# Optimization experiments

Measured on AMD Instinct MI355X. Metric: run time of the kernel, lower is better.

Reference implementation:

```python
"""Hybrid bidirectional encoder trunk (DEPTH layers), applied with the same weights to two request batches.

Each layer (sandwich RMSNorm around every sub-layer):
  h   = RMSNorm(x)
  z   = h @ w_in                     single combined input projection, columns partitioned as
        [MLA q-latent | MLA kv-latent | MLA shared rope key | dilated q | dilated k | dilated v]
  a   = multi-head latent attention (dense, bidirectional, decoupled rotary key)   (B,S,512)
  b   = dilated sliding-window attention, 3 (window,dilation) branches combined by
        softmax denominators, ALiBi distance penalty                               (B,S,512)
  x  += RMSNorm( concat[RMSNorm(a), RMSNorm(b)] @ w_out )
  x  += RMSNorm( relu(RMSNorm(x) @ w_up)^2 @ w_down )
Inputs : x_prompt (BATCH,SEQ,D_MODEL), x_sample (DEC_BATCH,DEC_SEQ,D_MODEL), per-layer weights stacked on a leading DEPTH axis.
Outputs: (y_prompt (BATCH,SEQ,D_MODEL), y_sample (DEC_BATCH,DEC_SEQ,D_MODEL)).
"""
import math
import jax, jax.numpy as jnp
from jax import lax

D_MODEL = 1024
BATCH = 4
SEQ = 8192
DEPTH = 2
DEC_BATCH = 8
DEC_SEQ = 2048

D_MIX = D_MODEL
MLA_HEADS = 8
MLA_NOPE = 64
MLA_ROPE = 32
MLA_V = 64
Q_LORA = 256
KV_LORA = 128
ROPE_THETA = 10000.0
Q_BLOCK = 128
DIL_HEADS = 8
DIL_HEAD_DIM = 64
DIL_PAIRS = ((128, 1), (512, 4), (2048, 16))
D_FF = 4 * D_MODEL
NORM_EPS = 1e-6
NEG_BIG = -1e30

MLA_OUT = MLA_HEADS * MLA_V
DIL_OUT = DIL_HEADS * DIL_HEAD_DIM
DIL_QKV = DIL_HEADS * DIL_HEAD_DIM
IN_COLS = Q_LORA + KV_LORA + MLA_ROPE + 3 * DIL_QKV


def rms_norm(x, g):
    xf = x.astype(jnp.float32)
    y = xf * lax.rsqrt(jnp.mean(xf * xf, axis=-1, keepdims=True) + NORM_EPS)
    return (y * g.astype(jnp.float32)).astype(x.dtype)


def rope_tables(S, dtype):
    half = MLA_ROPE // 2
    inv_freq = ROPE_THETA ** (-jnp.arange(half, dtype=jnp.float32) / half)
    ang = jnp.arange(S, dtype=jnp.float32)[:, None] * inv_freq[None, :]
    return jnp.cos(ang).astype(dtype), jnp.sin(ang).astype(dtype)


def apply_rope(x, cos, sin):
    half = x.shape[-1] // 2
    x1, x2 = x[..., :half], x[..., half:]
    c = cos[None, :, None, :]
    s = sin[None, :, None, :]
    return jnp.concatenate([x1 * c - x2 * s, x1 * s + x2 * c], axis=-1)


def mla_attention(lat_q, lat_kv, k_rope_raw, g_q_lat, w_uq, g_kv_lat, w_ukv):
    B, S, _ = lat_q.shape
    cos, sin = rope_tables(S, lat_q.dtype)
    q = jnp.einsum('bsr,rhd->bshd', rms_norm(lat_q, g_q_lat), w_uq)
    q = jnp.concatenate([q[..., :MLA_NOPE], apply_rope(q[..., MLA_NOPE:], cos, sin)], axis=-1)
    kv = jnp.einsum('bsr,rhd->bshd', rms_norm(lat_kv, g_kv_lat), w_ukv)
    k_nope, v = kv[..., :MLA_NOPE], kv[..., MLA_NOPE:]
    k_rope = apply_rope(k_rope_raw[:, :, None, :], cos, sin)
    k = jnp.concatenate([k_nope, jnp.broadcast_to(k_rope, (B, S, MLA_HEADS, MLA_ROPE))], axis=-1)
    scale = 1.0 / math.sqrt(MLA_NOPE + MLA_ROPE)
    nq = S // Q_BLOCK
    qb = jnp.moveaxis(q.reshape(B, nq, Q_BLOCK, MLA_HEADS, MLA_NOPE + MLA_ROPE), 1, 0)

    def attend(qblk):
        s = jnp.einsum('bqhd,bkhd->bhqk', qblk, k).astype(jnp.float32) * scale
        p = jax.nn.softmax(s, axis=-1)
        return jnp.einsum('bhqk,bkhd->bqhd', p.astype(v.dtype), v)

    o = lax.map(attend, qb)
    return jnp.moveaxis(o, 0, 1).reshape(B, S, MLA_OUT)


def fold(t, d):
    B, S = t.shape[:2]
    rest = t.shape[2:]
    t = t.reshape((B, S // d, d) + rest)
    t = jnp.moveaxis(t, 2, 1)
    return t.reshape((B * d, S // d) + rest)


def unfold(t, B, d):
    L = t.shape[1]
    rest = t.shape[2:]
    t = t.reshape((B, d, L) + rest)
    t = jnp.moveaxis(t, 1, 2)
    return t.reshape((B, L * d) + rest)


def banded_attention(q, k, v, n, d, slopes):
    Bp, L, H, D = q.shape
    nb = -(-L // n)
    Lp = nb * n
    qp = jnp.pad(q, ((0, 0), (0, Lp - L), (0, 0), (0, 0))).reshape(Bp, nb, n, H, D)
    pad_k = ((0, 0), (n, Lp - L + n), (0, 0), (0, 0))
    kr = jnp.pad(k, pad_k).reshape(Bp, nb + 2, n, H, D)
    vr = jnp.pad(v, pad_k).reshape(Bp, nb + 2, n, H, D)
    kw = jnp.concatenate([kr[:, :-2], kr[:, 1:-1], kr[:, 2:]], axis=2)
    vw = jnp.concatenate([vr[:, :-2], vr[:, 1:-1], vr[:, 2:]], axis=2)
    blk = jnp.arange(nb)[:, None]
    qidx = blk * n + jnp.arange(n)[None, :]
    kidx = blk * n - n + jnp.arange(3 * n)[None, :]
    rel = jnp.abs(kidx[:, None, :] - qidx[:, :, None])
    valid = (rel <= n) & (kidx[:, None, :] >= 0) & (kidx[:, None, :] < L)
    bias = -slopes[:, None, None, None] * (d * rel).astype(jnp.float32)[None]
    bias = jnp.moveaxis(bias, 0, 1)
    s = jnp.einsum('bnqhd,bnkhd->bnhqk', qp, kw).astype(jnp.float32) / math.sqrt(D)
    s = jnp.where(valid[:, None], s + bias[None], NEG_BIG)
    m = jnp.max(s, axis=-1)
    e = jnp.exp(s - m[..., None])
    den = jnp.sum(e, axis=-1)
    o = jnp.einsum('bnhqk,bnkhd->bnqhd', e.astype(v.dtype), vw).astype(jnp.float32)
    den_t = jnp.swapaxes(den, 2, 3)
    o = (o / den_t[..., None]).reshape(Bp, Lp, H, D)[:, :L]
    m_t = jnp.swapaxes(m, 2, 3).reshape(Bp, Lp, H)[:, :L]
    den_t = den_t.reshape(Bp, Lp, H)[:, :L]
    return o, m_t, den_t


def dilated_attention(q, k, v):
    B, S, H, D = q.shape
    slopes = 2.0 ** (-8.0 * (jnp.arange(H, dtype=jnp.float32) + 1.0) / H)
    outs, maxs, dens = [], [], []
    for window, d in DIL_PAIRS:
        n = window // (2 * d)
        o, m, den = banded_attention(fold(q, d), fold(k, d), fold(v, d), n, d, slopes)
        outs.append(unfold(o, B, d))
        maxs.append(unfold(m, B, d))
        dens.append(unfold(den, B, d))
    mx = jnp.stack(maxs)
    w = jnp.stack(dens) * jnp.exp(mx - jnp.max(mx, axis=0, keepdims=True))
    out = jnp.sum(w[..., None] * jnp.stack(outs), axis=0) / jnp.sum(w, axis=0)[..., None]
    return out.astype(q.dtype).reshape(B, S, H * D)


def encoder_layer(x, g_pre_mix, w_in, g_q_lat, w_uq, g_kv_lat, w_ukv, g_out_mla, g_out_dil,
                  w_out, g_post_mix, g_pre_mlp, w_up, w_down, g_post_mlp):
    B, S, _ = x.shape
    z = rms_norm(x, g_pre_mix) @ w_in
    c0 = Q_LORA
    c1 = c0 + KV_LORA
    c2 = c1 + MLA_ROPE
    c3 = c2 + DIL_QKV
    c4 = c3 + DIL_QKV
    a = mla_attention(z[..., :c0], z[..., c0:c1], z[..., c1:c2], g_q_lat, w_uq, g_kv_lat, w_ukv)
    hd = (B, S, DIL_HEADS, DIL_HEAD_DIM)
    b = dilated_attention(z[..., c2:c3].reshape(hd), z[..., c3:c4].reshape(hd), z[..., c4:].reshape(hd))
    mix = jnp.concatenate([rms_norm(a, g_out_mla), rms_norm(b, g_out_dil)], axis=-1) @ w_out
    x = x + rms_norm(mix, g_post_mix)
    u = jnp.square(jax.nn.relu(rms_norm(x, g_pre_mlp) @ w_up))
    return x + rms_norm(u @ w_down, g_post_mlp)


def setup_inputs(seed: int = 0) -> dict:
    key = jax.random.key(seed)
    ks = jax.random.split(key, 20)
    f32 = jnp.float32

    def nrm(k, shape, fan_in):
        return jax.random.normal(k, shape, f32) * (fan_in ** -0.5)

    def gain(k, dim):
        return 1.0 + 0.05 * jax.random.normal(k, (DEPTH, dim), f32)

    return {
        "x_prompt": jax.random.normal(ks[0], (BATCH, SEQ, D_MODEL), f32),
        "x_sample": jax.random.normal(ks[1], (DEC_BATCH, DEC_SEQ, D_MODEL), f32),
        "g_pre_mix": gain(ks[2], D_MODEL),
        "w_in": nrm(ks[3], (DEPTH, D_MODEL, IN_COLS), D_MODEL),
        "g_q_lat": gain(ks[4], Q_LORA),
        "w_uq": nrm(ks[5], (DEPTH, Q_LORA, MLA_HEADS, MLA_NOPE + MLA_ROPE), Q_LORA),
        "g_kv_lat": gain(ks[6], KV_LORA),
        "w_ukv": nrm(ks[7], (DEPTH, KV_LORA, MLA_HEADS, MLA_NOPE + MLA_V), KV_LORA),
        "g_out_mla": gain(ks[8], MLA_OUT),
        "g_out_dil": gain(ks[9], DIL_OUT),
        "w_out": nrm(ks[10], (DEPTH, D_MIX, D_MODEL), D_MIX),
        "g_post_mix": gain(ks[11], D_MODEL),
        "g_pre_mlp": gain(ks[12], D_MODEL),
        "w_up": nrm(ks[13], (DEPTH, D_MODEL, D_FF), D_MODEL),
        "w_down": nrm(ks[14], (DEPTH, D_FF, D_MODEL), D_FF),
        "g_post_mlp": gain(ks[15], D_MODEL),
    }


def reference(x_prompt, x_sample, g_pre_mix, w_in, g_q_lat, w_uq, g_kv_lat, w_ukv, g_out_mla,
              g_out_dil, w_out, g_post_mix, g_pre_mlp, w_up, w_down, g_post_mlp):
    def trunk(x):
        for l in range(DEPTH):
            x = encoder_layer(x, g_pre_mix[l], w_in[l], g_q_lat[l], w_uq[l], g_kv_lat[l], w_ukv[l],
                              g_out_mla[l], g_out_dil[l], w_out[l], g_post_mix[l], g_pre_mlp[l],
                              w_up[l], w_down[l], g_post_mlp[l])
        return x

    y_prompt = trunk(x_prompt)
    y_sample = trunk(x_sample)
    return (y_prompt, y_sample)
```

## Files before the change

### kernel.hip

```cpp
#include <hip/hip_runtime.h>
#include <hip/hip_cooperative_groups.h>
#include <cstdio>
#include <cstdint>
namespace cg = cooperative_groups;

#ifndef MK_MULTI
#define MK_MULTI 0
#endif

typedef unsigned short bf16_t;
typedef short bf16x8 __attribute__((ext_vector_type(8)));
typedef short s16x4 __attribute__((ext_vector_type(4)));
typedef float f32x4 __attribute__((ext_vector_type(4)));
typedef float f32x2 __attribute__((ext_vector_type(2)));
typedef float f32x16 __attribute__((ext_vector_type(16)));
typedef unsigned u32x4 __attribute__((ext_vector_type(4)));
#define LAS __attribute__((address_space(3)))

constexpr int MTOK = 49152, MPROMPT = 32768, DM = 1024, DEPTH = 2, DFF = 4096;
constexpr int NTHREADS = 512;
constexpr int LDS_BYTES = 144 * 1024;
constexpr float EPS = 1e-6f;
constexpr float LOG2E = 1.4426950408889634f;

// ... 363 lines not shown
        PM = fm_ + ((wgid_ % nig_) % gsz_); PN = (wgid_ % nig_) / gsz_; } while (0)
    if constexpr (CONT) {
    if ((int)blockIdx.x < nwg) {
        const int ntile = (nwg - (int)blockIdx.x + (int)gridDim.x - 1) / (int)gridDim.x;
        int pm, pn; TILE_OF((int)blockIdx.x, pm, pn);
        int brow = pm * BM, bcol = pn * BM;
        bf16x8 At[4][2], B0[2][2], B1[2][2];
        STAGE_B(SB(0, 0), bcol, 0); STAGE_A(SA(0, 0), brow, 0); STAGE_B(SB(0, 1), bcol + HALF, 0); STAGE_A(SA(0, 1), brow + HALF, 0);
        if (wr == 1) BAR;
        WAIT_V(4); BAR;
        STAGE_B(SB(1, 0), bcol, 1); STAGE_A(SA(1, 0), brow, 1); STAGE_B(SB(1, 1), bcol + HALF, 1);
        WAIT_V(6); BAR;
#pragma unroll 1
        for (int it = 0; it < ntile; ++it) {
            f32x4 acc[2][2][4][2];
#pragma unroll
            for (int a = 0; a < 2; ++a)
#pragma unroll
                for (int b = 0; b < 2; ++b)
#pragma unroll
                    for (int m = 0; m < 4; ++m)
#pragma unroll
                        for (int n = 0; n < 2; ++n) acc[a][b][m][n] = (f32x4){0.f, 0.f, 0.f, 0.f};
            const bool last_tile = (it + 1 == ntile);
            int pmn = pm, pnn = pn;
            if (!last_tile) TILE_OF((int)blockIdx.x + (it + 1) * (int)gridDim.x, pmn, pnn);
            const int brown = pmn * BM, bcoln = pnn * BM;
            const int tend = last_tile ? nt - 2 : nt;
#pragma unroll 1
            for (int t = 0; t < tend; t += 2) {
                {
                    const bool sw = (t + 2 >= nt);
                    const int br2 = sw ? brown : brow, bc2 = sw ? bcoln : bcol, t2 = sw ? 0 : t + 2;
                    LDB(B0, 0, 0); SCHED; LDA(At, 0, 0); STAGE_A(SA(1, 1), brow + HALF, t + 1);
                    WAIT_L(8); BAR; WAIT_L(0); MMA(0, 0, At, B0); BAR; SCHED;
                    LDB(B1, 0, 1); STAGE_B(SB(0, 0), bc2, t2);
                    BAR; WAIT_L(0); MMA(0, 1, At, B1); BAR;
                    LDA(At, 0, 1); STAGE_A(SA(0, 0), br2, t2);
                    BAR; WAIT_L(0); MMA(1, 0, At, B0); BAR; SCHED;
                    STAGE_B(SB(0, 1), bc2 + HALF, t2);
                    WAIT_V(6); BAR; MMA(1, 1, At, B1); BAR;
                    LDB(B0, 1, 0); SCHED; LDA(At, 1, 0); STAGE_A(SA(0, 1), br2 + HALF, t2);
                    WAIT_L(8); BAR; WAIT_L(0); MMA(0, 0, At, B0); BAR; SCHED;
                    LDB(B1, 1, 1); STAGE_B(SB(1, 0), bc2, t2 + 1);
                    BAR; WAIT_L(0); MMA(0, 1, At, B1); BAR;
                    LDA(At, 1, 1); STAGE_A(SA(1, 0), br2, t2 + 1);
                    BAR; WAIT_L(0); MMA(1, 0, At, B0); BAR; SCHED;
                    STAGE_B(SB(1, 1), bc2 + HALF, t2 + 1);
                    WAIT_V(6); BAR; MMA(1, 1, At, B1); BAR;
                }
            }
            if (last_tile) {
                {
                    { LDB(B0, 0, 0); LDA(At, 0, 0); STAGE_A(SA(1, 1), brow + HALF, nt - 1);
                      BAR; WAIT_L(0); MMA(0, 0, At, B0); BAR;
                      LDB(B1, 0, 1); BAR; WAIT_L(0); MMA(0, 1, At, B1); BAR;
                      LDA(At, 0, 1); WAIT_V(4); BAR; WAIT_L(0); MMA(1, 0, At, B0); MMA(1, 1, At, B1); BAR; }
                    { LDB(B0, 1, 0); LDA(At, 1, 0); WAIT_V(2); BAR; WAIT_L(0); MMA(0, 0, At, B0); BAR;
                      LDB(B1, 1, 1); WAIT_V(0); BAR; WAIT_L(0); MMA(0, 1, At, B1); BAR;
                      LDA(At, 1, 1); BAR; WAIT_L(0); MMA(1, 0, At, B0); MMA(1, 1, At, B1); BAR; }
                }
            }
            gemm_epilogue<EPI, LD>(acc, pm, pn, wid, e);
            pm = pmn; pn = pnn; brow = brown; bcol = bcoln;
        }
        if (wr == 0) BAR;
    }
    } else {
    if ((int)blockIdx.x < nwg) { int pm0_, pn0_; TILE_OF((int)blockIdx.x, pm0_, pn0_); const int brow = pm0_ * BM, bcol = pn0_ * BM;
        STAGE_B(SB(0, 0), bcol, 0); STAGE_A(SA(0, 0), brow, 0); STAGE_B(SB(0, 1), bcol + HALF, 0); STAGE_A(SA(0, 1), brow + HALF, 0); }
    for (int L = blockIdx.x; L < nwg; L += gridDim.x) {
        int pm, pn; TILE_OF(L, pm, pn);
        const int brow = pm * BM, bcol = pn * BM;
        f32x4 acc[2][2][4][2];
#pragma unroll
        for (int a = 0; a < 2; ++a)
#pragma unroll
            for (int b = 0; b < 2; ++b)
#pragma unroll
                for (int m = 0; m < 4; ++m)
#pragma unroll
                    for (int n = 0; n < 2; ++n) acc[a][b][m][n] = (f32x4){0.f, 0.f, 0.f, 0.f};
        bf16x8 At[4][2], B0[2][2], B1[2][2];
        if (wr == 1) BAR;
        WAIT_V(4); BAR;
        STAGE_B(SB(1, 0), bcol, 1); STAGE_A(SA(1, 0), brow, 1); STAGE_B(SB(1, 1), bcol + HALF, 1);
        WAIT_V(6); BAR;
        for (int t = 0; t < nt - 2; t += 2) {
            LDB(B0, 0, 0); SCHED; LDA(At, 0, 0); STAGE_A(SA(1, 1), brow + HALF, t + 1);
            WAIT_L(8); BAR; WAIT_L(0); MMA(0, 0, At, B0); BAR; SCHED;
            LDB(B1, 0, 1); STAGE_B(SB(0, 0), bcol, t + 2);
            BAR; WAIT_L(0); MMA(0, 1, At, B1); BAR;
            LDA(At, 0, 1); STAGE_A(SA(0, 0), brow, t + 2);
            BAR; WAIT_L(0); MMA(1, 0, At, B0); BAR; SCHED;
            STAGE_B(SB(0, 1), bcol + HALF, t + 2);
            WAIT_V(6); BAR; MMA(1, 1, At, B1); BAR;
            LDB(B0, 1, 0); SCHED; LDA(At, 1, 0); STAGE_A(SA(0, 1), brow + HALF, t + 2);
            WAIT_L(8); BAR; WAIT_L(0); MMA(0, 0, At, B0); BAR; SCHED;
            LDB(B1, 1, 1); STAGE_B(SB(1, 0), bcol, t + 3);
            BAR; WAIT_L(0); MMA(0, 1, At, B1); BAR;
            LDA(At, 1, 1); STAGE_A(SA(1, 0), brow, t + 3);
            BAR; WAIT_L(0); MMA(1, 0, At, B0); BAR; SCHED;
            STAGE_B(SB(1, 1), bcol + HALF, t + 3);
            WAIT_V(6); BAR; MMA(1, 1, At, B1); BAR;
        }
        { LDB(B0, 0, 0); LDA(At, 0, 0); STAGE_A(SA(1, 1), brow + HALF, nt - 1);
          BAR; WAIT_L(0); MMA(0, 0, At, B0); BAR;
          LDB(B1, 0, 1); BAR; WAIT_L(0); MMA(0, 1, At, B1); BAR;
          LDA(At, 0, 1); WAIT_V(4); BAR; WAIT_L(0); MMA(1, 0, At, B0); MMA(1, 1, At, B1); BAR; }
        { LDB(B0, 1, 0); LDA(At, 1, 0); WAIT_V(2); BAR; WAIT_L(0); MMA(0, 0, At, B0); BAR;
          LDB(B1, 1, 1); WAIT_V(0); BAR; WAIT_L(0); MMA(0, 1, At, B1); BAR;
          LDA(At, 1, 1); BAR; WAIT_L(0); MMA(1, 0, At, B0); MMA(1, 1, At, B1); BAR; }
        if (wr == 0) BAR;
        { const int Ln = L + (int)gridDim.x;
          if (Ln < nwg) { int pmn, pnn; TILE_OF(Ln, pmn, pnn); const int brn = pmn * BM, bcn = pnn * BM;
              STAGE_B(SB(0, 0), bcn, 0); STAGE_A(SA(0, 0), brn, 0); STAGE_B(SB(0, 1), bcn + HALF, 0); STAGE_A(SA(0, 1), brn + HALF, 0); } }
        gemm_epilogue<EPI, LD>(acc, pm, pn, wid, e);
    }
    }
#undef TILE_OF
#undef SA
#undef SB
#undef STAGE_A
#undef STAGE_B
#undef LDA
#undef LDB
#undef MMA
}

#define KSWZ(row, colB) ((row) * 256 + ((colB) ^ (((row) & 15) << 4)))
#define KSWZ64(row, colB) ((row) * 128 + ((colB) ^ ((((row) >> 1) & 7) << 4)))
#define SBAR() __builtin_amdgcn_sched_barrier(0)
__device__ __forceinline__ int crow(int r, int hi) { return (r & 3) + 8 * (r >> 2) + 4 * hi; }
__device__ __forceinline__ int v_st(int k, int c) { const int kk = (k & ~0xC) | ((k & 4) << 1) | ((k & 8) >> 1); return ((kk >> 3) * 2 + (c >> 5)) * 512 + ((kk & 7) * 32 + (c & 31)) * 2; }
__device__ __forceinline__ int v_rd_base(int lane) { return ((lane & 3) << 3) | (((lane >> 2) & 3) << 6) | (((lane >> 4) & 1) << 5) | (((lane >> 5) & 1) << 8); }
constexpr int v_rd_off(int d0, int ks, int half) { return ((ks * 2 + half) * 2 + d0) * 512; }
template <int OFF> __device__ __forceinline__ s16x4 tr_read(int vb) {
    s16x4 r; asm volatile("ds_read_b64_tr_b16 %0, %1 offset:%2" : "=&v"(r) : "v"(vb), "i"(OFF) : "memory"); return r;
}
template <int D0> __device__ __forceinline__ void pv_one(f32x16& od, int vb, bf16x8 pa0, bf16x8 pa1, bf16x8 pa2, bf16x8 pa3) {
    const s16x4 l0 = tr_read<v_rd_off(D0, 0, 0)>(vb), h0 = tr_read<v_rd_off(D0, 0, 1)>(vb), l1 = tr_read<v_rd_off(D0, 1, 0)>(vb), h1 = tr_read<v_rd_off(D0, 1, 1)>(vb);
    const s16x4 l2 = tr_read<v_rd_off(D0, 2, 0)>(vb), h2 = tr_read<v_rd_off(D0, 2, 1)>(vb), l3 = tr_read<v_rd_off(D0, 3, 0)>(vb), h3 = tr_read<v_rd_off(D0, 3, 1)>(vb);
    asm volatile("s_waitcnt lgkmcnt(0)" ::: "memory"); SBAR();
#define PK(L, H) (bf16x8){L[0], L[1], L[2], L[3], H[0], H[1], H[2], H[3]}
    od = __builtin_amdgcn_mfma_f32_32x32x16_bf16(pa0, PK(l0, h0), od, 0, 0, 0);
    od = __builtin_amdgcn_mfma_f32_32x32x16_bf16(pa1, PK(l1, h1), od, 0, 0, 0);
    od = __builtin_amdgcn_mfma_f32_32x32x16_bf16(pa2, PK(l2, h2), od, 0, 0, 0);
    od = __builtin_amdgcn_mfma_f32_32x32x16_bf16(pa3, PK(l3, h3), od, 0, 0, 0);
#undef PK
}
__device__ __forceinline__ void pv2(f32x16* o, int vb, bf16x8 pa0, bf16x8 pa1, bf16x8 pa2, bf16x8 pa3) {
    pv_one<0>(o[0], vb, pa0, pa1, pa2, pa3); pv_one<1>(o[1], vb, pa0, pa1, pa2, pa3);
}
template <int KS0> __device__ __forceinline__ void pv_half(f32x16* o, int vb, bf16x8 pa, bf16x8 pb) {
    const s16x4 l0 = tr_read<v_rd_off(0, KS0, 0)>(vb), h0 = tr_read<v_rd_off(0, KS0, 1)>(vb), l1 = tr_read<v_rd_off(0, KS0 + 1, 0)>(vb), h1 = tr_read<v_rd_off(0, KS0 + 1, 1)>(vb);
    const s16x4 m0 = tr_read<v_rd_off(1, KS0, 0)>(vb), n0 = tr_read<v_rd_off(1, KS0, 1)>(vb), m1 = tr_read<v_rd_off(1, KS0 + 1, 0)>(vb), n1 = tr_read<v_rd_off(1, KS0 + 1, 1)>(vb);
    asm volatile("s_waitcnt lgkmcnt(0)" ::: "memory"); SBAR();
#define PK(L, H) (bf16x8){L[0], L[1], L[2], L[3], H[0], H[1], H[2], H[3]}
    o[0] = __builtin_amdgcn_mfma_f32_32x32x16_bf16(pa, PK(l0, h0), o[0], 0, 0, 0);
    o[1] = __builtin_amdgcn_mfma_f32_32x32x16_bf16(pa, PK(m0, n0), o[1], 0, 0, 0);
    o[0] = __builtin_amdgcn_mfma_f32_32x32x16_bf16(pb, PK(l1, h1), o[0], 0, 0, 0);
    o[1] = __builtin_amdgcn_mfma_f32_32x32x16_bf16(pb, PK(m1, n1), o[1], 0, 0, 0);
#undef PK
}
#define PK4(P, BASE, OUT) do { unsigned a0 = cvtpk(P[BASE + 0], P[BASE + 1]), a1 = cvtpk(P[BASE + 2], P[BASE + 3]);   \
    unsigned b0 = cvtpk(P[BASE + 4], P[BASE + 5]), b1 = cvtpk(P[BASE + 6], P[BASE + 7]);                              \
    auto r0 = __builtin_amdgcn_permlane32_swap(a0, b0, false, false); auto r1 = __builtin_amdgcn_permlane32_swap(a1, b1, false, false); \
    u32x4 w_ = {r0[0], r1[0], r0[1], r1[1]}; OUT = *reinterpret_cast<bf16x8*>(&w_); } while (0)

constexpr float MLA_SCALE = 0.10206207261596577f;
constexpr float MLA_THR = 8.f;
constexpr int SHM_V = 64 * 64 * 2, SHM_K = 64 * 256;

__device__ __forceinline__ void mla_partialSM(f32x16& p0, f32x16& p1, float& m_reg, float& mn, float& alpha) {
    constexpr float C = MLA_SCALE * LOG2E;
    float pmax = p0[0];
#pragma unroll
    for (int r = 1; r < 16; ++r) pmax = fmaxf(pmax, p0[r]);
#pragma unroll
    for (int r = 0; r < 16; ++r) pmax = fmaxf(pmax, p1[r]);
    { auto rr = __builtin_amdgcn_permlane32_swap(__float_as_uint(pmax), __float_as_uint(pmax), false, false);
      pmax = fmaxf(__uint_as_float(rr[0]), __uint_as_float(rr[1])); }
    if (__builtin_expect(__all(pmax - m_reg <= MLA_THR / MLA_SCALE), 1)) { mn = m_reg; alpha = 1.f; }
    else { mn = fmaxf(m_reg, pmax); alpha = __builtin_amdgcn_exp2f((m_reg - mn) * C); m_reg = mn; }
    const float mnC = -mn * C;
#pragma unroll
    for (int r = 0; r < 16; ++r) p0[r] = fmaf(p0[r], C, mnC);
#pragma unroll
    for (int r = 0; r < 16; ++r) p1[r] = fmaf(p1[r], C, mnC);
#pragma unroll
    for (int r = 0; r < 16; ++r) p0[r] = __builtin_amdgcn_exp2f(p0[r]);
}
__device__ __forceinline__ void mla_finishSM(f32x16& p0, f32x16& p1, float alpha, float& l_reg, bf16x8& pa0, bf16x8& pa1, bf16x8& pa2, bf16x8& pa3) {
#pragma unroll
    for (int r = 0; r < 16; ++r) p1[r] = __builtin_amdgcn_exp2f(p1[r]);
    float ps = 0;
#pragma unroll
    for (int r = 0; r < 16; ++r) ps += p0[r];
#pragma unroll
    for (int r = 0; r < 16; ++r) ps += p1[r];
    { auto rr = __builtin_amdgcn_permlane32_swap(__float_as_uint(ps), __float_as_uint(ps), false, false);
      ps = __uint_as_float(rr[0]) + __uint_as_float(rr[1]); }
    l_reg = l_reg * alpha + ps;
    PK4(p0, 0, pa0); PK4(p0, 8, pa1); PK4(p1, 0, pa2); PK4(p1, 8, pa3);
}
constexpr float MLA_THR2 = 8.f;
template <bool FIRST>
__device__ __forceinline__ void mla_partialSM2(f32x16& p0, f32x16& p1, f32x16& negm, float& alpha) {
    float pmax = p0[0];
#pragma unroll
    for (int r = 1; r < 16; ++r) pmax = fmaxf(pmax, p0[r]);
#pragma unroll
    for (int r = 0; r < 16; ++r) pmax = fmaxf(pmax, p1[r]);
    { auto rr = __builtin_amdgcn_permlane32_swap(__float_as_uint(pmax), __float_as_uint(pmax), false, false);
      pmax = fmaxf(__uint_as_float(rr[0]), __uint_as_float(rr[1])); }
    alpha = 1.f;
    if (FIRST || !__builtin_expect(__all(pmax <= MLA_THR2), 1)) {
        const float delta = FIRST ? pmax : fmaxf(pmax, 0.f);
        if (!FIRST) alpha = __builtin_amdgcn_exp2f(-delta);
        const float nm = negm[0] - delta;
#pragma unroll
        for (int r = 0; r < 16; ++r) { p0[r] -= delta; p1[r] -= delta; negm[r] = nm; }
    }
#pragma unroll
    for (int r = 0; r < 16; ++r) p0[r] = __builtin_amdgcn_exp2f(p0[r]);
}
__device__ __forceinline__ void mla_qkt2(f32x16& p0, f32x16& p1, const f32x16& negm, const char* Ks, const bf16x8* qr, int r32, int hi) {
    p0 = negm; p1 = negm;
#pragma unroll
    for (int d0 = 0; d0 < 6; ++d0) { const int cb = (d0 * 16 + hi * 8) * 2;
        const bf16x8 b0 = *reinterpret_cast<const bf16x8*>(Ks + KSWZ(r32, cb));
        const bf16x8 b1 = *reinterpret_cast<const bf16x8*>(Ks + KSWZ(32 + r32, cb));
        p0 = __builtin_amdgcn_mfma_f32_32x32x16_bf16(b0, qr[d0], p0, 0, 0, 0);
        p1 = __builtin_amdgcn_mfma_f32_32x32x16_bf16(b1, qr[d0], p1, 0, 0, 0); }
}
__device__ __forceinline__ void mla_qkt(f32x16& p0, f32x16& p1, const char* Ks, const bf16x8* qr, int r32, int hi) {
    p0 = f32x16{}; p1 = f32x16{};
#pragma unroll
    for (int d0 = 0; d0 < 6; ++d0) { const int cb = (d0 * 16 + hi * 8) * 2;
        const bf16x8 b0 = *reinterpret_cast<const bf16x8*>(Ks + KSWZ(r32, cb));
        const bf16x8 b1 = *reinterpret_cast<const bf16x8*>(Ks + KSWZ(32 + r32, cb));
        p0 = __builtin_amdgcn_mfma_f32_32x32x16_bf16(b0, qr[d0], p0, 0, 0, 0);
        p1 = __builtin_amdgcn_mfma_f32_32x32x16_bf16(b1, qr[d0], p1, 0, 0, 0); }
}

__device__ __forceinline__ void mla_unit(const bf16_t* __restrict__ Qb, const bf16_t* __restrict__ Kh, const bf16_t* __restrict__ Rh, bf16_t* __restrict__ Ob, int seq, int qpos0, const float* __restrict__ cosT, const float* __restrict__ sinT, char* lds, int p_tid) {
    const int tid = p_tid, wid = tid >> 6, lane = tid & 63, r32 = lane & 31, hi = lane >> 5;
    char* V_lds = lds; char* K_lds = lds + 3 * SHM_V;
    float* wsf = (float*)(lds + 3 * SHM_V + 3 * SHM_K) + wid * 64; float* li_l = wsf; float* al_l = wsf + 32;
    bf16_t* stg = (bf16_t*)(lds + 3 * SHM_V + 3 * SHM_K + 2048) + wid * 2048;
    float l_reg = 0; f32x16 o[2] = {}; f32x16 negm = {}; bf16x8 qr[6];
    const bf16_t* Qw = Qb + (size_t)(wid * 32 + r32) * 768 + hi * 8;
#pragma unroll
    for (int d0 = 0; d0 < 6; ++d0) qr[d0] = *reinterpret_cast<const bf16x8*>(Qw + d0 * 16);
    {
        const int sq = qpos0 + wid * 32 + r32;
        const f32x4 c0 = *(const f32x4*)(cosT + sq * 16 + hi * 8), c1 = *(const f32x4*)(cosT + sq * 16 + hi * 8 + 4);
        const f32x4 s0 = *(const f32x4*)(sinT + sq * 16 + hi * 8), s1 = *(const f32x4*)(sinT + sq * 16 + hi * 8 + 4);
        float a[8], b[8];
#pragma unroll
        for (int j = 0; j < 8; ++j) { const float x1 = bf2f((unsigned short)qr[4][j]), x2 = bf2f((unsigned short)qr[5][j]);
            const float c = j < 4 ? c0[j & 3] : c1[j & 3], s = j < 4 ? s0[j & 3] : s1[j & 3];
            a[j] = x1 * c - x2 * s; b[j] = x1 * s + x2 * c; }
        u32x4 wa = {cvtpk(a[0], a[1]), cvtpk(a[2], a[3]), cvtpk(a[4], a[5]), cvtpk(a[6], a[7])};
        u32x4 wb = {cvtpk(b[0], b[1]), cvtpk(b[2], b[3]), cvtpk(b[4], b[5]), cvtpk(b[6], b[7])};
        qr[4] = *reinterpret_cast<bf16x8*>(&wa); qr[5] = *reinterpret_cast<bf16x8*>(&wb);
    }
    const int skey = tid >> 3, sc = (tid & 7) * 8;
    const int rkey = (tid & 255) >> 2, rc = (tid & 3) * 8;
    const int vst = v_st(skey, sc), kst = KSWZ(skey, sc * 2), rst = KSWZ(rkey, (64 + rc) * 2);
    const int vb0 = (int)(uintptr_t)V_lds + v_rd_base(lane);
    struct { bf16x8 v, k, r; } sr_[1];
#define SLOAD(i, k0) do { const bf16_t* kp_ = Kh + (size_t)((k0) + skey) * 1024 + sc; sr_[i].v = *reinterpret_cast<const bf16x8*>(kp_ + 64); \
        sr_[i].k = *reinterpret_cast<const bf16x8*>(kp_); sr_[i].r = *reinterpret_cast<const bf16x8*>(Rh + (size_t)((k0) + rkey) * 32 + rc); } while (0)
#define SWRITE(b, i) do { *(bf16x8*)(V_lds + (b) * SHM_V + vst) = sr_[i].v; *(bf16x8*)(K_lds + (b) * SHM_K + kst) = sr_[i].k; \
        *(bf16x8*)(K_lds + (b) * SHM_K + rst) = sr_[i].r; } while (0)
#define SWAIT() asm volatile("s_waitcnt vmcnt(0)" ::: "memory")
#define RESC(a) do { if (__any((a) < 1.f)) { if (hi == 0) al_l[r32] = (a); asm volatile("s_waitcnt lgkmcnt(0)" ::: "memory"); \
        _Pragma("unroll") for (int d = 0; d < 2; ++d) _Pragma("unroll") for (int r = 0; r < 16; ++r) o[d][r] *= al_l[crow(r, hi)]; } } while (0)
    f32x16 pA0, pA1, pB0, pB1; float alA, alB; bf16x8 pa0, pa1, pa2, pa3; const int NT = seq / 64;
    SLOAD(0, 0);
    SWAIT(); SWRITE(0, 0); SLOAD(0, 64);
    __syncthreads();
    SWAIT(); SWRITE(1, 0); SLOAD(0, 128);
    mla_qkt2(pA0, pA1, negm, K_lds, qr, r32, hi); mla_partialSM2<true>(pA0, pA1, negm, alA);
    int sp = 0, sc_ = 1, sn = 2;
    for (int j = 1; j + 1 < NT; j += 2) {
        __syncthreads();
        SBAR(); mla_qkt2(pB0, pB1, negm, K_lds + sc_ * SHM_K, qr, r32, hi);
        mla_finishSM(pA0, pA1, alA, l_reg, pa0, pa1, pa2, pa3); SBAR();
        pv2(o, vb0 + sp * SHM_V, pa0, pa1, pa2, pa3); SBAR();
        SWAIT(); SWRITE(sn, 0); if (j + 2 < NT) SLOAD(0, (j + 2) * 64);
        mla_partialSM2<false>(pB0, pB1, negm, alB);
        RESC(alB);
        { const int t_ = sp; sp = sc_; sc_ = sn; sn = t_; }
        __syncthreads();
        SBAR(); mla_qkt2(pA0, pA1, negm, K_lds + sc_ * SHM_K, qr, r32, hi);
        mla_finishSM(pB0, pB1, alB, l_reg, pa0, pa1, pa2, pa3); SBAR();
        pv2(o, vb0 + sp * SHM_V, pa0, pa1, pa2, pa3); SBAR();
        SWAIT(); SWRITE(sn, 0); if (j + 3 < NT) SLOAD(0, (j + 3) * 64);
        mla_partialSM2<false>(pA0, pA1, negm, alA);
        RESC(alA);
        { const int t_ = sp; sp = sc_; sc_ = sn; sn = t_; }
    }
    __syncthreads();
    SBAR(); mla_qkt2(pB0, pB1, negm, K_lds + sc_ * SHM_K, qr, r32, hi);
    mla_finishSM(pA0, pA1, alA, l_reg, pa0, pa1, pa2, pa3); SBAR();
    pv2(o, vb0 + sp * SHM_V, pa0, pa1, pa2, pa3); mla_partialSM2<false>(pB0, pB1, negm, alB);
    RESC(alB);
    mla_finishSM(pB0, pB1, alB, l_reg, pa0, pa1, pa2, pa3); SBAR();
    pv2(o, vb0 + sc_ * SHM_V, pa0, pa1, pa2, pa3);
    if (hi == 0) li_l[r32] = l_reg; asm volatile("s_waitcnt lgkmcnt(0)" ::: "memory");
    float rli[16];
#pragma unroll
    for (int r = 0; r < 16; ++r) rli[r] = __builtin_amdgcn_rcpf(li_l[crow(r, hi)]);
#pragma unroll
    for (int r = 0; r < 16; r += 1) { const int orow = crow(r, hi);
#pragma unroll
        for (int d0 = 0; d0 < 2; ++d0) stg[orow * 64 + d0 * 32 + r32] = (bf16_t)(cvtpk(o[d0][r] * rli[r], 0.f) & 0xffffu); }
    asm volatile("s_waitcnt lgkmcnt(0)" ::: "memory");
    bf16_t* Ow = Ob + (size_t)(wid * 32) * 1024;
#pragma unroll
    for (int i = 0; i < 4; ++i) { const int row = i * 8 + (lane >> 3), ch = lane & 7; const u32x4 v = *(const u32x4*)(stg + row * 64 + ch * 8); *(u32x4*)(Ow + (size_t)row * 1024 + ch * 8) = v; }
    __syncthreads();
#undef SLOAD
#undef SWRITE
#undef SWAIT
}

__device__ __forceinline__ void mla_phase(const Params& p, char* lds, int p_tid) {
    const bf16_t* Q = (const bf16_t*)(p.ws + WS_U + U_Q); const bf16_t* KV = (const bf16_t*)(p.ws + WS_U + U_KV); const bf16_t* KR = (const bf16_t*)(p.ws + WS_U + U_KR);
    bf16_t* H = (bf16_t*)(p.ws + WS_H);
    for (int u = blockIdx.x; u < 1536; u += gridDim.x) {
        int tok0, qb, h, seq;
        if (u < 1024) { const int i = u >> 8, c = u & 255, bh = i * 8 + (c & 7); qb = c >> 3; h = bh & 7; tok0 = (bh >> 3) * 8192; seq = 8192; }
        else { const int u2 = u - 1024, i = u2 >> 8, c = u2 & 255, bh = (i * 8 + (c & 7)) * 4 + (c >> 6); qb = (c >> 3) & 7; h = bh & 7; tok0 = MPROMPT + (bh >> 3) * 2048; seq = 2048; }
        const int q0 = tok0 + qb * 256;
        mla_unit(Q + (size_t)q0 * 768 + h * 96, KV + (size_t)tok0 * 1024 + h * 128, KR + (size_t)tok0 * 32, H + (size_t)q0 * 1024 + h * 64, seq, qb * 256, (const float*)(p.ws + WS_COS), (const float*)(p.ws + WS_SIN), lds, p_tid);
    }
}

__device__ __forceinline__ void dil_qkt(f32x16& p0, f32x16& p1, const char* Ks, const bf16x8* qr, int r32, int hi) {
    p0 = f32x16{}; p1 = f32x16{};
#pragma unroll
    for (int d0 = 0; d0 < 4; ++d0) { const int cb = (d0 * 16 + hi * 8) * 2;
        const bf16x8 b0 = *reinterpret_cast<const bf16x8*>(Ks + KSWZ64(r32, cb));
        const bf16x8 b1 = *reinterpret_cast<const bf16x8*>(Ks + KSWZ64(32 + r32, cb));
        p0 = __builtin_amdgcn_mfma_f32_32x32x16_bf16(b0, qr[d0], p0, 0, 0, 0);
        p1 = __builtin_amdgcn_mfma_f32_32x32x16_bf16(b1, qr[d0], p1, 0, 0, 0); }
}
struct DilU { int tokbase, L, d, rr, h, br, I0; };
__device__ __forceinline__ DilU dil_decode(int u) {
    int seg, b, br, rr, qb, hd;
    if (u < 3072) { seg = 0; const int bh = u / 96; b = bh >> 3; hd = bh & 7; const int rem = u % 96; br = rem >> 5; const int x = rem & 31;
        if (br == 0) { rr = 0; qb = x; } else if (br == 1) { rr = x & 3; qb = x >> 2; } else { rr = x & 15; qb = x >> 4; } }
    else { seg = 1; const int u2 = u - 3072; const int bh = u2 >> 5; b = bh >> 3; hd = bh & 7; const int rem = u2 & 31;
        if (rem < 8) { br = 0; rr = 0; qb = rem; } else if (rem < 16) { br = 1; rr = (rem - 8) & 3; qb = (rem - 8) >> 2; } else { br = 2; rr = rem - 16; qb = 0; } }
    DilU r; r.h = hd; r.br = br; r.rr = rr; r.I0 = qb * 256;
    r.tokbase = seg ? MPROMPT + b * 2048 : b * 8192;
    r.d = br == 0 ? 1 : (br == 1 ? 4 : 16); r.L = (seg ? 2048 : 8192) / r.d;
    return r;
}
__device__ __forceinline__ void dil_phase(const Params& p, char* lds, int p_tid) {
    const bf16_t* ZD = (const bf16_t*)(p.ws + WS_U + U_ZD);
    const int tid = p_tid, wid = tid >> 6, lane = tid & 63, r32 = lane & 31, hi = lane >> 5;
    char* K_lds = lds; char* V_lds = lds + 6 * 8192;
    float* wsf = (float*)(lds + 12 * 8192) + wid * 64; float* li_l = wsf; float* al_l = wsf + 32;
    bf16_t* stg = (bf16_t*)(lds + 12 * 8192 + 2048) + wid * 2048;
    const int skey = tid >> 3, sc = (tid & 7) * 8;
    const int kst = KSWZ64(skey, sc * 2), vst = v_st(skey, sc);
    const int vb0 = (int)(uintptr_t)V_lds + v_rd_base(lane);
#define DIL_LOAD(U) bf16x8 kreg[6], vreg[6], qreg[4]; do { const int KB_ = (U).I0 - 64; \
        _Pragma("unroll") for (int T = 0; T < 6; ++T) { int kf = KB_ + 64 * T + skey; kf = kf < 0 ? 0 : (kf > (U).L - 1 ? (U).L - 1 : kf); \
            const size_t ro = (size_t)((U).tokbase + kf * (U).d + (U).rr) * 64 + sc; \
            kreg[T] = *reinterpret_cast<const bf16x8*>(ZD + (size_t)(8 + (U).h) * MTOK * 64 + ro); vreg[T] = *reinterpret_cast<const bf16x8*>(ZD + (size_t)(16 + (U).h) * MTOK * 64 + ro); } \
        { int qfc = (U).I0 + wid * 32 + r32; qfc = qfc > (U).L - 1 ? (U).L - 1 : qfc; \
          const bf16_t* qp = ZD + (size_t)(U).h * MTOK * 64 + (size_t)((U).tokbase + qfc * (U).d + (U).rr) * 64 + hi * 8; \
          _Pragma("unroll") for (int d0 = 0; d0 < 4; ++d0) qreg[d0] = *reinterpret_cast<const bf16x8*>(qp + d0 * 16); } } while (0)
    for (int u = blockIdx.x; u < 5120; u += gridDim.x) {
        const DilU cur = dil_decode(u);
        bf16x8 qr[4];
        { DIL_LOAD(cur);
#pragma unroll
          for (int T = 0; T < 6; ++T) { *(bf16x8*)(K_lds + T * 8192 + kst) = kreg[T]; *(bf16x8*)(V_lds + T * 8192 + vst) = vreg[T]; }
#pragma unroll
          for (int d0 = 0; d0 < 4; ++d0) qr[d0] = qreg[d0]; }
        __syncthreads();
        const int L = cur.L, d = cur.d, I0 = cur.I0, KB = I0 - 64, h = cur.h, rr = cur.rr, tokbase = cur.tokbase;
        bf16_t* OB = (bf16_t*)(p.ws + WS_U + U_OB) + (size_t)cur.br * MTOK * 512;
        f32x2* ML = (f32x2*)(p.ws + WS_U + U_ML) + (size_t)cur.br * MTOK * 8;
        const int qf = I0 + wid * 32 + r32;
        const bool wv = (I0 + wid * 32) < L;
        const bool edge = (KB < 0) || (KB + 384 > L);
        float m_reg = -1e30f, l_reg = 0.f; f32x16 o[2] = {};
        if (wv) {
            const float nsl = -__builtin_amdgcn_exp2f(-(float)(h + 1)) * (float)d * LOG2E;
            const float kh = (float)(4 * hi);
            const int T0 = wid >> 1;
            f32x16 P[3][2];
#pragma unroll
            for (int tt = 0; tt < 3; ++tt) { P[tt][0] = f32x16{}; P[tt][1] = f32x16{}; }
            const bool odd = (wid & 1) != 0;
#pragma unroll
            for (int d0 = 0; d0 < 4; ++d0) { const int cb = (d0 * 16 + hi * 8) * 2;
                const char* K0 = K_lds + T0 * 8192; const char* K1 = K0 + 8192; const char* K2 = K1 + 8192;
                const bf16x8 b01 = *reinterpret_cast<const bf16x8*>(K0 + KSWZ64(32 + r32, cb));
                const bf16x8 b10 = *reinterpret_cast<const bf16x8*>(K1 + KSWZ64(r32, cb)), b11 = *reinterpret_cast<const bf16x8*>(K1 + KSWZ64(32 + r32, cb));
                const bf16x8 b20 = *reinterpret_cast<const bf16x8*>(K2 + KSWZ64(r32, cb));
                P[0][1] = __builtin_amdgcn_mfma_f32_32x32x16_bf16(b01, qr[d0], P[0][1], 0, 0, 0);
                P[1][0] = __builtin_amdgcn_mfma_f32_32x32x16_bf16(b10, qr[d0], P[1][0], 0, 0, 0);
                P[1][1] = __builtin_amdgcn_mfma_f32_32x32x16_bf16(b11, qr[d0], P[1][1], 0, 0, 0);
                P[2][0] = __builtin_amdgcn_mfma_f32_32x32x16_bf16(b20, qr[d0], P[2][0], 0, 0, 0); }
            if (!odd) {
#pragma unroll
                for (int d0 = 0; d0 < 4; ++d0) { const bf16x8 b00 = *reinterpret_cast<const bf16x8*>(K_lds + T0 * 8192 + KSWZ64(r32, (d0 * 16 + hi * 8) * 2));
                    P[0][0] = __builtin_amdgcn_mfma_f32_32x32x16_bf16(b00, qr[d0], P[0][0], 0, 0, 0); }
            } else {
#pragma unroll
                for (int d0 = 0; d0 < 4; ++d0) { const bf16x8 b21 = *reinterpret_cast<const bf16x8*>(K_lds + (T0 + 2) * 8192 + KSWZ64(32 + r32, (d0 * 16 + hi * 8) * 2));
                    P[2][1] = __builtin_amdgcn_mfma_f32_32x32x16_bf16(b21, qr[d0], P[2][1], 0, 0, 0); }
            }
            float pm0 = -3.0e38f, pm1 = -3.0e38f;
#pragma unroll
            for (int tt = 0; tt < 3; ++tt) {
                const int kbase = KB + 64 * (T0 + tt);
                const float rbh = (float)(kbase - qf) + kh;
                if (!edge) {
#pragma unroll
                    for (int r = 0; r < 16; ++r) {
                        const float c_r = (float)((r & 3) + 8 * (r >> 2));
                        const float a0 = __builtin_fabsf(rbh + c_r), a1 = __builtin_fabsf(rbh + (c_r + 32.f));
                        const float s0 = fmaf(a0, nsl, P[tt][0][r]), s1 = fmaf(a1, nsl, P[tt][1][r]);
                        P[tt][0][r] = (a0 <= 64.f) ? s0 : -1e30f; P[tt][1][r] = (a1 <= 64.f) ? s1 : -1e30f;
                        pm0 = fmaxf(pm0, P[tt][0][r]); pm1 = fmaxf(pm1, P[tt][1][r]);
                    }
                } else {
                    const float klo = (float)(-kbase) - kh, khi_ = (float)(L - kbase) - kh;
#pragma unroll
                    for (int r = 0; r < 16; ++r) {
                        const float c_r = (float)((r & 3) + 8 * (r >> 2));
                        const float a0 = __builtin_fabsf(rbh + c_r), a1 = __builtin_fabsf(rbh + (c_r + 32.f));
                        const float s0 = fmaf(a0, nsl, P[tt][0][r]), s1 = fmaf(a1, nsl, P[tt][1][r]);
                        P[tt][0][r] = ((a0 <= 64.f) && (c_r >= klo) && (c_r < khi_)) ? s0 : -1e30f;
                        P[tt][1][r] = ((a1 <= 64.f) && (c_r + 32.f >= klo) && (c_r + 32.f < khi_)) ? s1 : -1e30f;
                        pm0 = fmaxf(pm0, P[tt][0][r]); pm1 = fmaxf(pm1, P[tt][1][r]);
                    }
                }
            }
            float pmax = fmaxf(pm0, pm1);
            { auto rr2 = __builtin_amdgcn_permlane32_swap(__float_as_uint(pmax), __float_as_uint(pmax), false, false);
              pmax = fmaxf(__uint_as_float(rr2[0]), __uint_as_float(rr2[1])); }
            m_reg = pmax;
            float ps0 = 0.f, ps1 = 0.f;
#pragma unroll
            for (int tt = 0; tt < 3; ++tt)
#pragma unroll
                for (int r = 0; r < 16; ++r) { P[tt][0][r] = __builtin_amdgcn_exp2f(P[tt][0][r] - pmax); P[tt][1][r] = __builtin_amdgcn_exp2f(P[tt][1][r] - pmax); ps0 += P[tt][0][r]; ps1 += P[tt][1][r]; }
            float ps = ps0 + ps1;
            { auto rr2 = __builtin_amdgcn_permlane32_swap(__float_as_uint(ps), __float_as_uint(ps), false, false);
              ps = __uint_as_float(rr2[0]) + __uint_as_float(rr2[1]); }
            l_reg = ps;
#pragma unroll
            for (int tt = 0; tt < 3; ++tt) {
                bf16x8 pa0, pa1, pa2, pa3;
                PK4(P[tt][0], 0, pa0); PK4(P[tt][0], 8, pa1); PK4(P[tt][1], 0, pa2); PK4(P[tt][1], 8, pa3);
                const int vb_ = vb0 + (T0 + tt) * 8192;
                if (tt != 0 || !odd) pv_half<0>(o, vb_, pa0, pa1);
                if (tt != 2 || odd) pv_half<2>(o, vb_, pa2, pa3);
            }
        }
        if (wv) {
            if (hi == 0) { li_l[r32] = l_reg; ML[(size_t)(tokbase + qf * d + rr) * 8 + h] = (f32x2){m_reg, l_reg}; }
            asm volatile("s_waitcnt lgkmcnt(0)" ::: "memory");
            float rli[16];
#pragma unroll
            for (int r = 0; r < 16; ++r) rli[r] = __builtin_amdgcn_rcpf(li_l[crow(r, hi)]);
#pragma unroll
            for (int r = 0; r < 16; ++r) { const int orow = crow(r, hi);
#pragma unroll
                for (int d0 = 0; d0 < 2; ++d0) stg[orow * 64 + d0 * 32 + r32] = (bf16_t)(cvtpk(o[d0][r] * rli[r], 0.f) & 0xffffu); }
            asm volatile("s_waitcnt lgkmcnt(0)" ::: "memory");
#pragma unroll
            for (int i = 0; i < 4; ++i) { const int row = i * 8 + (lane >> 3), ch = lane & 7; const u32x4 v = *(const u32x4*)(stg + row * 64 + ch * 8);
                const int qrow = I0 + wid * 32 + row;
                *(u32x4*)(OB + (size_t)(tokbase + qrow * d + rr) * 512 + h * 64 + ch * 8) = v; }
        }
        __syncthreads();
    }
#undef DIL_LOAD
}
#undef RESC


template <int L>
__device__ __forceinline__ void layer_phase(const Params& p, int s, char* lds, int wave) {
    const int p_tid = phase_tid(wave);
    unsigned char* ws = p.ws;
    bf16_t* H = (bf16_t*)(ws + WS_H); bf16_t* U = (bf16_t*)(ws + WS_U);
    EpiArgs e{}; e.cosT = (const float*)(ws + WS_COS); e.sinT = (const float*)(ws + WS_SIN);
    if (s == 0) {
        e.o0 = (bf16_t*)(ws + WS_U + U_LAT); e.o1 = (bf16_t*)(ws + WS_U + U_ZD);
        gemm_phase<EPI_Z, 2048, 1024, 0>(H, (const bf16_t*)(ws + WS_WIN), e, lds, p_tid);
    } else if (s == 1) {
        latent_pass(p, L, p_tid);
        dil_phase(p, lds, p_tid);
    } else if (s == 2) {
        e.o0 = (bf16_t*)(ws + WS_U + U_Q);
        gemm_phase<EPI_QSCALE, 768, 256, 768>((const bf16_t*)(ws + WS_U + U_LQN), (const bf16_t*)(ws + WS_WUQ), e, lds, p_tid);
        __syncthreads();
        e.o0 = (bf16_t*)(ws + WS_U + U_KV);
        gemm_phase<EPI_PLAIN, 1024, 128, 1024, false>((const bf16_t*)(ws + WS_U + U_LKVN), (const bf16_t*)(ws + WS_WUKV), e, lds, phase_tid(wave));
    } else if (s == 3) {
        mla_phase(p, lds, p_tid);
    } else if (s == 4) {
        combine_pass(p, L, p_tid);
    } else if (s == 5) {
        e.o0 = (bf16_t*)(ws + WS_U + U_MIX);
        gemm_phase<EPI_PLAIN, 1024, 1024, 1024>(H, (const bf16_t*)(ws + WS_WOUT), e, lds, p_tid);
    } else if (s == 6) {
        rowpass(p, L == 0, (const bf16_t*)(ws + WS_U + U_MIX), p.in[11] + L * 1024, p.in[12] + L * 1024, H, p_tid, false);
    } else if (s == 7) {
        e.o0 = U;
        gemm_phase<EPI_RELU2, 4096, 1024, 4096>(H, (const bf16_t*)(ws + WS_WUP), e, lds, p_tid);
    } else if (s == 8) {
        e.o0 = H;
        gemm_phase<EPI_PLAIN, 1024, 4096, 1024>(U, (const bf16_t*)(ws + WS_WDN), e, lds, p_tid);
    } else {
        if (L + 1 < DEPTH) convert_weights(p, L + 1, lds, p_tid);
        rowpass(p, false, H, p.in[15] + L * 1024, (L + 1 < DEPTH) ? p.in[2] + (L + 1) * 1024 : nullptr, H, p_tid, L + 1 == DEPTH);
    }
}

__device__ __forceinline__ void grid_barrier(unsigned* cnt, unsigned target, int p_tid) {
    asm volatile("s_waitcnt vmcnt(0) lgkmcnt(0)" ::: "memory");
    __syncthreads();
    if ((p_tid >> 6) == 0) {
        __builtin_amdgcn_fence(__ATOMIC_RELEASE, "agent");
        asm volatile("s_waitcnt vmcnt(0)" ::: "memory");
        if (p_tid == 0) {
            __hip_atomic_fetch_add(cnt, 1u, __ATOMIC_RELAXED, __HIP_MEMORY_SCOPE_AGENT);
            while (__hip_atomic_load(cnt, __ATOMIC_RELAXED, __HIP_MEMORY_SCOPE_AGENT) < target) __builtin_amdgcn_s_sleep(1);
        }
        __builtin_amdgcn_fence(__ATOMIC_ACQUIRE, "agent");
        asm volatile("s_waitcnt vmcnt(0)" ::: "memory");
    }
    __syncthreads();
}

constexpr int PH_PER_LAYER = 10;
constexpr int NPHASE = 1 + PH_PER_LAYER * DEPTH;

__global__ void __launch_bounds__(NTHREADS) fwd_megakernel(Params p) {
    extern __shared__ __attribute__((aligned(16))) char shm[];
    const int lo = p.ph_lo, hi = p.ph_hi;
    const int wave = __builtin_amdgcn_readfirstlane((int)(threadIdx.x >> 6));
    unsigned* bar_cnt = (unsigned*)(p.ws + WS_BAR);
    if (hi - lo > 1) {
        if (blockIdx.x == 0 && threadIdx.x == 0) __hip_atomic_store(bar_cnt, 0u, __ATOMIC_RELAXED, __HIP_MEMORY_SCOPE_AGENT);
        cg::this_grid().sync();
    }
    const unsigned nblk = gridDim.x;
#ifndef DUP_MASK
#define DUP_MASK 0
#endif
#define PHASE(k, body) if (lo <= (k) && (k) < hi) { body; if ((DUP_MASK >> (k)) & 1) { __syncthreads(); body; } if ((k) + 1 < hi) grid_barrier(bar_cnt, (unsigned)((k) - lo + 1) * nblk, phase_tid(wave)); }
    PHASE(0, { const int p_tid = phase_tid(wave); convert_weights(p, 0, shm, p_tid); rope_table(p, p_tid); rowpass(p, true, nullptr, nullptr, p.in[2], (bf16_t*)(p.ws + WS_H), p_tid, false); })
    PHASE(1, layer_phase<0>(p, 0, shm, wave))
    PHASE(2, layer_phase<0>(p, 1, shm, wave))
    PHASE(3, layer_phase<0>(p, 2, shm, wave))
    PHASE(4, layer_phase<0>(p, 3, shm, wave))
    PHASE(5, layer_phase<0>(p, 4, shm, wave))
    PHASE(6, layer_phase<0>(p, 5, shm, wave))
    PHASE(7, layer_phase<0>(p, 6, shm, wave))
    PHASE(8, layer_phase<0>(p, 7, shm, wave))
    PHASE(9, layer_phase<0>(p, 8, shm, wave))
    PHASE(10, layer_phase<0>(p, 9, shm, wave))
    PHASE(11, layer_phase<1>(p, 0, shm, wave))
    PHASE(12, layer_phase<1>(p, 1, shm, wave))
    PHASE(13, layer_phase<1>(p, 2, shm, wave))
    PHASE(14, layer_phase<1>(p, 3, shm, wave))
    PHASE(15, layer_phase<1>(p, 4, shm, wave))
    PHASE(16, layer_phase<1>(p, 5, shm, wave))
    PHASE(17, layer_phase<1>(p, 6, shm, wave))
    PHASE(18, layer_phase<1>(p, 7, shm, wave))
    PHASE(19, layer_phase<1>(p, 8, shm, wave))
    PHASE(20, layer_phase<1>(p, 9, shm, wave))
#undef PHASE
}

extern "C" void kernel_launch(void* const* d_in, const int* in_sizes, int n_in, void* d_out, int out_size, void* d_ws, size_t ws_size, hipStream_t stream) {
    static int grid_blocks = 0;
    if (grid_blocks == 0) {
        if (n_in != 16 || out_size != MTOK * DM || ws_size < WS_END) {
            fprintf(stderr, "kernel_launch: shape/workspace mismatch: n_in %d out %d ws %zu (need %zu)\n", n_in, out_size, ws_size, (size_t)WS_END);
            grid_blocks = -1; return;
        }
        int dev = 0, cus = 0, per_cu = 0;
        hipGetDevice(&dev);
        hipDeviceGetAttribute(&cus, hipDeviceAttributeMultiprocessorCount, dev);
        if (hipFuncSetAttribute((const void*)fwd_megakernel, hipFuncAttributeMaxDynamicSharedMemorySize, LDS_BYTES) != hipSuccess) {
            fprintf(stderr, "kernel_launch: hipFuncSetAttribute failed\n"); grid_blocks = -1; return;
        }
        hipOccupancyMaxActiveBlocksPerMultiprocessor(&per_cu, (const void*)fwd_megakernel, NTHREADS, LDS_BYTES);
        if (per_cu < 1) per_cu = 1;
        if (per_cu > 1) per_cu = 1;
        grid_blocks = cus * per_cu;
        (void)hipGetLastError();
    }
    if (grid_blocks < 0) return;
    Params p{};
    for (int i = 0; i < 16; ++i) p.in[i] = (const float*)d_in[i];
    p.out = (float*)d_out; p.ws = (unsigned char*)d_ws;
#if MK_MULTI
    for (int ph = 0; ph < NPHASE; ++ph) {
        p.ph_lo = ph; p.ph_hi = ph + 1;
        hipLaunchKernelGGL(fwd_megakernel, dim3(grid_blocks), dim3(NTHREADS), LDS_BYTES, stream, p);
    }
#else
    p.ph_lo = 0; p.ph_hi = NPHASE;
    void* args[] = {&p};
    hipError_t e = hipLaunchCooperativeKernel((const void*)fwd_megakernel, dim3(grid_blocks), dim3(NTHREADS), args, LDS_BYTES, stream);
// ... 4 lines not shown
```

Before: 5.484 ms.

## Drop band-skipping of dead key sub-tiles and split MLA PV around staging

In the dilated-window attention, the per-wave parity logic that skipped the fully masked 32-key sub-tiles (first half for odd waves, last half for even) is removed. Every wave now computes all six QK^T sub-tiles and full PV for the three key tiles, which adds MFMA work but gives uniform control flow and fewer LDS read variants. In the MLA loop, the PV for the two output halves is split so the second half runs after the next K/V tile is written to LDS and the following global load is issued, aiming to overlap the memory staging with MFMA work.

```diff
diff --git a/kernel.hip b/kernel.hip
--- a/kernel.hip
+++ b/kernel.hip
@@ -539,17 +539,6 @@
 __device__ __forceinline__ void pv2(f32x16* o, int vb, bf16x8 pa0, bf16x8 pa1, bf16x8 pa2, bf16x8 pa3) {
     pv_one<0>(o[0], vb, pa0, pa1, pa2, pa3); pv_one<1>(o[1], vb, pa0, pa1, pa2, pa3);
 }
-template <int KS0> __device__ __forceinline__ void pv_half(f32x16* o, int vb, bf16x8 pa, bf16x8 pb) {
-    const s16x4 l0 = tr_read<v_rd_off(0, KS0, 0)>(vb), h0 = tr_read<v_rd_off(0, KS0, 1)>(vb), l1 = tr_read<v_rd_off(0, KS0 + 1, 0)>(vb), h1 = tr_read<v_rd_off(0, KS0 + 1, 1)>(vb);
-    const s16x4 m0 = tr_read<v_rd_off(1, KS0, 0)>(vb), n0 = tr_read<v_rd_off(1, KS0, 1)>(vb), m1 = tr_read<v_rd_off(1, KS0 + 1, 0)>(vb), n1 = tr_read<v_rd_off(1, KS0 + 1, 1)>(vb);
-    asm volatile("s_waitcnt lgkmcnt(0)" ::: "memory"); SBAR();
-#define PK(L, H) (bf16x8){L[0], L[1], L[2], L[3], H[0], H[1], H[2], H[3]}
-    o[0] = __builtin_amdgcn_mfma_f32_32x32x16_bf16(pa, PK(l0, h0), o[0], 0, 0, 0);
-    o[1] = __builtin_amdgcn_mfma_f32_32x32x16_bf16(pa, PK(m0, n0), o[1], 0, 0, 0);
-    o[0] = __builtin_amdgcn_mfma_f32_32x32x16_bf16(pb, PK(l1, h1), o[0], 0, 0, 0);
-    o[1] = __builtin_amdgcn_mfma_f32_32x32x16_bf16(pb, PK(m1, n1), o[1], 0, 0, 0);
-#undef PK
-}
 #define PK4(P, BASE, OUT) do { unsigned a0 = cvtpk(P[BASE + 0], P[BASE + 1]), a1 = cvtpk(P[BASE + 2], P[BASE + 3]);   \
     unsigned b0 = cvtpk(P[BASE + 4], P[BASE + 5]), b1 = cvtpk(P[BASE + 6], P[BASE + 7]);                              \
     auto r0 = __builtin_amdgcn_permlane32_swap(a0, b0, false, false); auto r1 = __builtin_amdgcn_permlane32_swap(a1, b1, false, false); \
@@ -676,16 +665,18 @@
         __syncthreads();
         SBAR(); mla_qkt2(pB0, pB1, negm, K_lds + sc_ * SHM_K, qr, r32, hi);
         mla_finishSM(pA0, pA1, alA, l_reg, pa0, pa1, pa2, pa3); SBAR();
-        pv2(o, vb0 + sp * SHM_V, pa0, pa1, pa2, pa3); SBAR();
+        pv_one<0>(o[0], vb0 + sp * SHM_V, pa0, pa1, pa2, pa3); SBAR();
         SWAIT(); SWRITE(sn, 0); if (j + 2 < NT) SLOAD(0, (j + 2) * 64);
+        pv_one<1>(o[1], vb0 + sp * SHM_V, pa0, pa1, pa2, pa3);
         mla_partialSM2<false>(pB0, pB1, negm, alB);
         RESC(alB);
         { const int t_ = sp; sp = sc_; sc_ = sn; sn = t_; }
         __syncthreads();
         SBAR(); mla_qkt2(pA0, pA1, negm, K_lds + sc_ * SHM_K, qr, r32, hi);
         mla_finishSM(pB0, pB1, alB, l_reg, pa0, pa1, pa2, pa3); SBAR();
-        pv2(o, vb0 + sp * SHM_V, pa0, pa1, pa2, pa3); SBAR();
+        pv_one<0>(o[0], vb0 + sp * SHM_V, pa0, pa1, pa2, pa3); SBAR();
         SWAIT(); SWRITE(sn, 0); if (j + 3 < NT) SLOAD(0, (j + 3) * 64);
+        pv_one<1>(o[1], vb0 + sp * SHM_V, pa0, pa1, pa2, pa3);
         mla_partialSM2<false>(pA0, pA1, negm, alA);
         RESC(alA);
         { const int t_ = sp; sp = sc_; sc_ = sn; sn = t_; }
@@ -787,26 +778,13 @@
             f32x16 P[3][2];
 #pragma unroll
             for (int tt = 0; tt < 3; ++tt) { P[tt][0] = f32x16{}; P[tt][1] = f32x16{}; }
-            const bool odd = (wid & 1) != 0;
 #pragma unroll
             for (int d0 = 0; d0 < 4; ++d0) { const int cb = (d0 * 16 + hi * 8) * 2;
-                const char* K0 = K_lds + T0 * 8192; const char* K1 = K0 + 8192; const char* K2 = K1 + 8192;
-                const bf16x8 b01 = *reinterpret_cast<const bf16x8*>(K0 + KSWZ64(32 + r32, cb));
-                const bf16x8 b10 = *reinterpret_cast<const bf16x8*>(K1 + KSWZ64(r32, cb)), b11 = *reinterpret_cast<const bf16x8*>(K1 + KSWZ64(32 + r32, cb));
-                const bf16x8 b20 = *reinterpret_cast<const bf16x8*>(K2 + KSWZ64(r32, cb));
-                P[0][1] = __builtin_amdgcn_mfma_f32_32x32x16_bf16(b01, qr[d0], P[0][1], 0, 0, 0);
-                P[1][0] = __builtin_amdgcn_mfma_f32_32x32x16_bf16(b10, qr[d0], P[1][0], 0, 0, 0);
-                P[1][1] = __builtin_amdgcn_mfma_f32_32x32x16_bf16(b11, qr[d0], P[1][1], 0, 0, 0);
-                P[2][0] = __builtin_amdgcn_mfma_f32_32x32x16_bf16(b20, qr[d0], P[2][0], 0, 0, 0); }
-            if (!odd) {
-#pragma unroll
-                for (int d0 = 0; d0 < 4; ++d0) { const bf16x8 b00 = *reinterpret_cast<const bf16x8*>(K_lds + T0 * 8192 + KSWZ64(r32, (d0 * 16 + hi * 8) * 2));
-                    P[0][0] = __builtin_amdgcn_mfma_f32_32x32x16_bf16(b00, qr[d0], P[0][0], 0, 0, 0); }
-            } else {
-#pragma unroll
-                for (int d0 = 0; d0 < 4; ++d0) { const bf16x8 b21 = *reinterpret_cast<const bf16x8*>(K_lds + (T0 + 2) * 8192 + KSWZ64(32 + r32, (d0 * 16 + hi * 8) * 2));
-                    P[2][1] = __builtin_amdgcn_mfma_f32_32x32x16_bf16(b21, qr[d0], P[2][1], 0, 0, 0); }
-            }
+#pragma unroll
+                for (int tt = 0; tt < 3; ++tt) { const char* Ks = K_lds + (T0 + tt) * 8192;
+                    const bf16x8 b0 = *reinterpret_cast<const bf16x8*>(Ks + KSWZ64(r32, cb)), b1 = *reinterpret_cast<const bf16x8*>(Ks + KSWZ64(32 + r32, cb));
+                    P[tt][0] = __builtin_amdgcn_mfma_f32_32x32x16_bf16(b0, qr[d0], P[tt][0], 0, 0, 0);
+                    P[tt][1] = __builtin_amdgcn_mfma_f32_32x32x16_bf16(b1, qr[d0], P[tt][1], 0, 0, 0); } }
             float pm0 = -3.0e38f, pm1 = -3.0e38f;
 #pragma unroll
             for (int tt = 0; tt < 3; ++tt) {
@@ -851,9 +829,7 @@
             for (int tt = 0; tt < 3; ++tt) {
                 bf16x8 pa0, pa1, pa2, pa3;
                 PK4(P[tt][0], 0, pa0); PK4(P[tt][0], 8, pa1); PK4(P[tt][1], 0, pa2); PK4(P[tt][1], 8, pa3);
-                const int vb_ = vb0 + (T0 + tt) * 8192;
-                if (tt != 0 || !odd) pv_half<0>(o, vb_, pa0, pa1);
-                if (tt != 2 || odd) pv_half<2>(o, vb_, pa2, pa3);
+                pv2(o, vb0 + (T0 + tt) * 8192, pa0, pa1, pa2, pa3);
             }
         }
         if (wv) {
```

Result: no change. 5.379 ms (-1.9%).
